# Optimization experiments

Measured on AMD Instinct MI355X. Metric: run time of the kernel, lower is better.

The kernel has to match this reference:

```python
"""One inference step of a hybrid decoder trunk (DEPTH layers, parallel head groups, Hymba-style).

Each layer:
  h = RMSNorm(x); proj = h @ w_in, whose columns are split between two head groups:
    (A) multi-scale causal pooling mixer: 4 channel groups with trailing windows 2/4/8/16
        (cumulative-sum form, mean over available positions minus the token itself),
        then a per-group linear map and a learned per-channel scale;
    (B) RWKV-7 time mixer: 16 heads of 64, token shift, data-dependent decay,
        generalised delta-rule matrix state S <- S diag(w) + (S a) b^T + v k^T, y = S r,
        per-head GroupNorm, r*k bonus term, output gate.
  x = x + concat(A, B) @ w_out
  x = x + SwiGLU(RMSNorm(x))
Final RMSNorm.

Inputs:
  x_prompt    (BATCH, SEQ, D_MODEL)          new sequences at positions 0..SEQ-1
  x_sample    (DEC_BATCH, DEC_SEQ, D_MODEL)  new tokens at positions PAST_LEN..PAST_LEN+DEC_SEQ-1
  state_pool  (DEPTH, DEC_BATCH, POOL_HIST, POOL_WIDTH)             last 15 pooling-mixer input rows
  state_shift (DEPTH, DEC_BATCH, SHIFT_WIDTH)                       last projected RWKV row (token shift)
  state_wkv   (DEPTH, DEC_BATCH, N_HEADS, HEAD_DIM, HEAD_DIM)       RWKV-7 matrix state [value, key]
  followed by the layer weights.
Outputs (tuple):
  y_prompt          (BATCH, SEQ, D_MODEL)
  y_sample          (DEC_BATCH, DEC_SEQ, D_MODEL)
  new_pool_prompt   (DEPTH, BATCH, POOL_HIST, POOL_WIDTH)
  new_shift_prompt  (DEPTH, BATCH, SHIFT_WIDTH)
  new_wkv_prompt    (DEPTH, BATCH, N_HEADS, HEAD_DIM, HEAD_DIM)
  new_pool_sample   (DEPTH, DEC_BATCH, POOL_HIST, POOL_WIDTH)
  new_shift_sample  (DEPTH, DEC_BATCH, SHIFT_WIDTH)
  new_wkv_sample    (DEPTH, DEC_BATCH, N_HEADS, HEAD_DIM, HEAD_DIM)
"""
import jax
import jax.numpy as jnp
from jax import lax

D_MODEL = 2048
BATCH = 4
SEQ = 2048
DEPTH = 1
DEC_BATCH = 128
DEC_SEQ = 1
PAST_LEN = 16384

MIX_WIDTH = D_MODEL
POOL_WIDTH = MIX_WIDTH // 2
RWKV_WIDTH = MIX_WIDTH - POOL_WIDTH
POOL_WINDOWS = (2, 4, 8, 16)
N_POOL_GROUPS = len(POOL_WINDOWS)
POOL_GROUP = POOL_WIDTH // N_POOL_GROUPS
POOL_HIST = max(POOL_WINDOWS) - 1
HEAD_DIM = 64
N_HEADS = RWKV_WIDTH // HEAD_DIM
DECAY_RANK = 64
AAA_RANK = 64
GATE_RANK = 160
SHIFT_WIDTH = 3 * RWKV_WIDTH + DECAY_RANK + AAA_RANK + GATE_RANK
PROJ_WIDTH = POOL_WIDTH + SHIFT_WIDTH
D_FF = ((8 * D_MODEL + 3 * 256 - 1) // (3 * 256)) * 256
RMS_EPS = 1e-6
GN_EPS = 64e-5
NORM_EPS_SQ = 1e-24


def rmsnorm(x, g):
    x32 = x.astype(jnp.float32)
    y = x32 * lax.rsqrt(jnp.mean(x32 * x32, axis=-1, keepdims=True) + RMS_EPS)
    return (y * g.astype(jnp.float32)).astype(x.dtype)


def pool_mixer(u, prev, start, w_pool, pool_scale):
    B, T, _ = u.shape
    full = jnp.concatenate([prev.astype(u.dtype), u], axis=1)
    cs = jnp.pad(jnp.cumsum(full.astype(jnp.float32), axis=1), ((0, 0), (1, 0), (0, 0)))
    pos = (start + jnp.arange(T)).astype(jnp.float32)
    end = POOL_HIST + 1
    means = []
    for g, w in enumerate(POOL_WINDOWS):
        c = slice(g * POOL_GROUP, (g + 1) * POOL_GROUP)
        s = cs[:, end:end + T, c] - cs[:, end - w:end - w + T, c]
        cnt = jnp.minimum(pos + 1.0, float(w))
        means.append(s / cnt[None, :, None])
    pooled = jnp.concatenate(means, axis=-1) - u.astype(jnp.float32)
    pooled = pooled.reshape(B, T, N_POOL_GROUPS, POOL_GROUP)
    out = jnp.einsum('btgc,gcd->btgd', pooled, w_pool.astype(jnp.float32))
    out = out.reshape(B, T, POOL_WIDTH) * pool_scale.astype(jnp.float32)
    return out, full[:, -POOL_HIST:]


def wkv_scan(state0, r, decay, k, v, aa, bb):
    def step(S, inp):
        r_t, w_t, k_t, v_t, a_t, b_t = inp
        Sa = jnp.einsum('bhvk,bhk->bhv', S, a_t)
        S = S * w_t[:, :, None, :] + Sa[..., None] * b_t[:, :, None, :] + v_t[..., None] * k_t[:, :, None, :]
        y = jnp.einsum('bhvk,bhk->bhv', S, r_t)
        return S, y
    xs = (jnp.moveaxis(r, 1, 0), jnp.moveaxis(decay, 1, 0), jnp.moveaxis(k, 1, 0),
          jnp.moveaxis(v, 1, 0), jnp.moveaxis(aa, 1, 0), jnp.moveaxis(bb, 1, 0))
    S, ys = lax.scan(step, state0, xs)
    return jnp.moveaxis(ys, 0, 1), S


def rwkv7_mixer(p, shift_prev, wkv_prev, mu_shift, w0, w2, a0, a2, g2, k_k, k_a, r_k, gn_w, gn_b):
    B, T, _ = p.shape
    C = RWKV_WIDTH
    f32 = jnp.float32
    p32 = p.astype(f32)
    p_prev = jnp.concatenate([shift_prev.astype(f32)[:, None, :], p32[:, :-1]], axis=1)
    pm = p32 + (p_prev - p32) * mu_shift.astype(f32)
    r = pm[..., :C]
    k = pm[..., C:2 * C]
    v = pm[..., 2 * C:3 * C]
    o = 3 * C
    wd = pm[..., o:o + DECAY_RANK]
    o = o + DECAY_RANK
    ad = pm[..., o:o + AAA_RANK]
    o = o + AAA_RANK
    gd = pm[..., o:o + GATE_RANK]
    w = -jax.nn.softplus(-(w0.astype(f32) + jnp.tanh(wd) @ w2.astype(f32))) - 0.5
    decay = jnp.exp(-jnp.exp(w))
    a = jax.nn.sigmoid(a0.astype(f32) + ad @ a2.astype(f32))
    gate = jax.nn.sigmoid(gd) @ g2.astype(f32)
    kk = (k * k_k.astype(f32)).reshape(B, T, N_HEADS, HEAD_DIM)
    kk = kk * lax.rsqrt(jnp.maximum(jnp.sum(kk * kk, axis=-1, keepdims=True), NORM_EPS_SQ))
    k = k * (1.0 + (a - 1.0) * k_a.astype(f32))
    rh = r.reshape(B, T, N_HEADS, HEAD_DIM)
    kh = k.reshape(B, T, N_HEADS, HEAD_DIM)
    vh = v.reshape(B, T, N_HEADS, HEAD_DIM)
    ah = a.reshape(B, T, N_HEADS, HEAD_DIM)
    dh = decay.reshape(B, T, N_HEADS, HEAD_DIM)
    y, wkv_new = wkv_scan(wkv_prev.astype(f32), rh, dh, kh, vh, -kk, kk * ah)
    mu = jnp.mean(y, axis=-1, keepdims=True)
    var = jnp.mean(jnp.square(y - mu), axis=-1, keepdims=True)
    yn = ((y - mu) * lax.rsqrt(var + GN_EPS)).reshape(B, T, C) * gn_w.astype(f32) + gn_b.astype(f32)
    bonus = jnp.sum(rh * kh * r_k.astype(f32), axis=-1, keepdims=True) * vh
    out = (yn + bonus.reshape(B, T, C)) * gate
    return out, p[:, -1], wkv_new


def mixer_block(x, pool_prev, shift_prev, wkv_prev, start, norm_mix, w_in, w_pool, pool_scale,
                mu_shift, w0, w2, a0, a2, g2, k_k, k_a, r_k, gn_w, gn_b, w_out):
    h = rmsnorm(x, norm_mix)
    proj = jnp.einsum('btd,de->bte', h, w_in)
    pool_out, pool_new = pool_mixer(proj[..., :POOL_WIDTH], pool_prev, start, w_pool, pool_scale)
    rwkv_out, shift_new, wkv_new = rwkv7_mixer(proj[..., POOL_WIDTH:], shift_prev, wkv_prev, mu_shift,
                                               w0, w2, a0, a2, g2, k_k, k_a, r_k, gn_w, gn_b)
    mix = jnp.concatenate([pool_out, rwkv_out], axis=-1).astype(x.dtype)
    x = x + jnp.einsum('btc,cd->btd', mix, w_out)
    return x, pool_new, shift_new, wkv_new.astype(wkv_prev.dtype)


def swiglu_ffn(x, norm_ffn, w_gate, w_up, w_down):
    h = rmsnorm(x, norm_ffn)
    u = jax.nn.silu(h @ w_gate) * (h @ w_up)
    return x + u @ w_down


def setup_inputs(seed: int = 0) -> dict:
    key = jax.random.key(seed)
    ks = list(jax.random.split(key, 32))

    def nrm(i, shape, scale):
        return scale * jax.random.normal(ks[i], shape, jnp.float32)

    C = RWKV_WIDTH
    n = jnp.arange(C, dtype=jnp.float32) / (C - 1)
    w0_base = -6.0 + 5.0 * n ** 0.85 + 0.5
    return {
        "x_prompt": nrm(0, (BATCH, SEQ, D_MODEL), 1.0),
        "x_sample": nrm(1, (DEC_BATCH, DEC_SEQ, D_MODEL), 1.0),
        "state_pool": nrm(2, (DEPTH, DEC_BATCH, POOL_HIST, POOL_WIDTH), 1.0),
        "state_shift": nrm(3, (DEPTH, DEC_BATCH, SHIFT_WIDTH), 1.0),
        "state_wkv": nrm(4, (DEPTH, DEC_BATCH, N_HEADS, HEAD_DIM, HEAD_DIM), 0.5),
        "norm_mix": 1.0 + nrm(5, (DEPTH, D_MODEL), 0.02),
        "w_in": nrm(6, (DEPTH, D_MODEL, PROJ_WIDTH), D_MODEL ** -0.5),
        "w_pool": nrm(7, (DEPTH, N_POOL_GROUPS, POOL_GROUP, POOL_GROUP), POOL_GROUP ** -0.5),
        "pool_scale": 1.0 + nrm(8, (DEPTH, POOL_WIDTH), 0.1),
        "mu_shift": jax.random.uniform(ks[9], (DEPTH, SHIFT_WIDTH), jnp.float32),
        "w0": w0_base[None, :] + nrm(10, (DEPTH, C), 0.1),
        "w2": nrm(11, (DEPTH, DECAY_RANK, C), 0.5 * DECAY_RANK ** -0.5),
        "a0": nrm(12, (DEPTH, C), 0.1),
        "a2": nrm(13, (DEPTH, AAA_RANK, C), AAA_RANK ** -0.5),
        "g2": nrm(14, (DEPTH, GATE_RANK, C), GATE_RANK ** -0.5),
        "k_k": 0.85 + nrm(15, (DEPTH, C), 0.02),
        "k_a": 1.0 + nrm(16, (DEPTH, C), 0.02),
        "r_k": nrm(17, (DEPTH, N_HEADS, HEAD_DIM), 0.1),
        "gn_w": 1.0 + nrm(18, (DEPTH, C), 0.02),
        "gn_b": nrm(19, (DEPTH, C), 0.02),
        "w_out": nrm(20, (DEPTH, MIX_WIDTH, D_MODEL), MIX_WIDTH ** -0.5),
        "norm_ffn": 1.0 + nrm(21, (DEPTH, D_MODEL), 0.02),
        "w_gate": nrm(22, (DEPTH, D_MODEL, D_FF), D_MODEL ** -0.5),
        "w_up": nrm(23, (DEPTH, D_MODEL, D_FF), D_MODEL ** -0.5),
        "w_down": nrm(24, (DEPTH, D_FF, D_MODEL), D_FF ** -0.5),
        "norm_final": 1.0 + nrm(25, (D_MODEL,), 0.02),
    }


def reference(x_prompt, x_sample, state_pool, state_shift, state_wkv, norm_mix, w_in, w_pool,
              pool_scale, mu_shift, w0, w2, a0, a2, g2, k_k, k_a, r_k, gn_w, gn_b, w_out,
              norm_ffn, w_gate, w_up, w_down, norm_final):
    def run_group(x, pool_st, shift_st, wkv_st, start):
        pools, shifts, wkvs = [], [], []
        for l in range(DEPTH):
            x, p_new, s_new, w_new = mixer_block(
                x, pool_st[l], shift_st[l], wkv_st[l], start, norm_mix[l], w_in[l], w_pool[l],
                pool_scale[l], mu_shift[l], w0[l], w2[l], a0[l], a2[l], g2[l], k_k[l], k_a[l],
                r_k[l], gn_w[l], gn_b[l], w_out[l])
            x = swiglu_ffn(x, norm_ffn[l], w_gate[l], w_up[l], w_down[l])
            pools.append(p_new)
            shifts.append(s_new)
            wkvs.append(w_new)
        return rmsnorm(x, norm_final), jnp.stack(pools), jnp.stack(shifts), jnp.stack(wkvs)

    B = x_prompt.shape[0]
    pool0 = jnp.zeros((DEPTH, B, POOL_HIST, POOL_WIDTH), x_prompt.dtype)
    shift0 = jnp.zeros((DEPTH, B, SHIFT_WIDTH), x_prompt.dtype)
    wkv0 = jnp.zeros((DEPTH, B, N_HEADS, HEAD_DIM, HEAD_DIM), state_wkv.dtype)
    y_prompt, new_pool_prompt, new_shift_prompt, new_wkv_prompt = run_group(x_prompt, pool0, shift0, wkv0, 0)
    y_sample, new_pool_sample, new_shift_sample, new_wkv_sample = run_group(
        x_sample, state_pool, state_shift, state_wkv, PAST_LEN)
    return (y_prompt, y_sample, new_pool_prompt, new_shift_prompt, new_wkv_prompt,
            new_pool_sample, new_shift_sample, new_wkv_sample)
```

## Files before the change

kernel.hip:

```cpp
#include <hip/hip_runtime.h>
#include <hip/hip_cooperative_groups.h>
#include <cstdio>
namespace cg = cooperative_groups;

#define LAS __attribute__((address_space(3)))
typedef unsigned short bf16_t;
typedef short bf16x8 __attribute__((ext_vector_type(8)));
typedef float f32x4 __attribute__((ext_vector_type(4)));
typedef float f32x2 __attribute__((ext_vector_type(2)));
typedef unsigned u32x4 __attribute__((ext_vector_type(4)));
typedef unsigned u32x2 __attribute__((ext_vector_type(2)));

constexpr int D = 2048, TT = 2048, MPR = 8192, MSA = 128, MV = 8320, MPAD = 8448;
constexpr int PW = 1024, SW = 3360, PJ = 4384, PJP = 4608, DFF = 5632, CW = 1024, NH = 16;
constexpr int NTHR = 512, LDS_BYTES = 131072 + 16, LDS_ST_OFF = 131072;
constexpr float RMS_EPS = 1e-6f, GN_EPS = 64e-5f;

constexpr size_t WS_WIN = 0;
constexpr size_t WS_WOUT = WS_WIN + (size_t)PJP * D * 2;
constexpr size_t WS_WGU = WS_WOUT + (size_t)D * D * 2;
constexpr size_t WS_WDN = WS_WGU + (size_t)2 * DFF * D * 2;
constexpr size_t WS_WPOOL = WS_WDN + (size_t)D * DFF * 2;
constexpr size_t WS_WLORA = WS_WPOOL + (size_t)4 * 256 * 256 * 2;
constexpr size_t WS_R1 = WS_WLORA + (size_t)3 * 1024 * 256 * 2;
// ... 265 lines not shown
        const int row0 = u.pm * 256 + wr * 64 + fr, col0 = coff + u.pn * 256 + wc * 32 + 8 * fq;
#pragma unroll
        for (int bj = 0; bj < 2; ++bj) {
            const int c = col0 + bj * 128;
            f32x4 s0, s1;
            if (MODE == 0) { s0 = vec ? *(const f32x4*)(vec + c) : (f32x4){1.f, 1.f, 1.f, 1.f}; s1 = vec ? *(const f32x4*)(vec + c + 4) : (f32x4){1.f, 1.f, 1.f, 1.f}; }
            else { s0 = *(const f32x4*)(vec + c); s1 = *(const f32x4*)(vec + c + 4); }
#pragma unroll
            for (int ai = 0; ai < 2; ++ai)
#pragma unroll
                for (int m = 0; m < 4; ++m) {
                    f32x4 v0 = acc[ai][bj][m][0], v1 = acc[ai][bj][m][1];
                    if (MODE == 0) { v0 = v0 * s0; v1 = v1 * s1; }
                    else {
#pragma unroll
                        for (int j = 0; j < 4; ++j) { v0[j] = sigmoidf_(v0[j] + s0[j]); v1[j] = sigmoidf_(v1[j] + s1[j]); } }
                    u32x4 w; w.x = pk_bf16(v0[0], v0[1]); w.y = pk_bf16(v0[2], v0[3]); w.z = pk_bf16(v1[0], v1[1]); w.w = pk_bf16(v1[2], v1[3]);
                    *(u32x4*)(O + (size_t)(row0 + ai * 128 + m * 16) * ldc + c) = w;
                }
        }
    }
};
struct EpiP3 {
    static constexpr bool PERM = true, AFTER_DRAIN = false;
    bf16_t* MixO; float* DecO; bf16_t* AO; bf16_t* GO; const float* pscale; const float* w0v; const float* a0v;
    __device__ __forceinline__ void operator()(const f32x4 (&acc)[2][2][4][2], const Unit& u, int wr, int wc, int fr, int fq) const {
        const bool pool = u.pn < 4; const int sgm = (u.pn - 4) >> 2;
        const int mode = pool ? 0 : (sgm == 0 ? 2 : (sgm == 1 ? 1 : 0)), ldc = pool ? D : CW;
        bf16_t* o0 = MixO; bf16_t* o1 = AO; bf16_t* o2 = GO; const float* v0 = pscale; const float* v1 = w0v; const float* v2 = a0v;
        asm volatile("" : "+s"(o0), "+s"(o1), "+s"(o2), "+s"(v0), "+s"(v1), "+s"(v2));
        bf16_t* Ob = pool ? o0 : (sgm == 1 ? o1 : o2); float* Of = DecO;
        const float* vec = pool ? v0 : (sgm == 0 ? v1 : (sgm == 1 ? v2 : (const float*)nullptr));
        const int row0 = u.pm * 256 + wr * 64 + fr, col0 = (pool ? u.pn * 256 : ((u.pn - 4) & 3) * 256) + wc * 32 + 8 * fq;
#pragma unroll
        for (int bj = 0; bj < 2; ++bj) {
            const int c = col0 + bj * 128;
            const f32x4 one = (f32x4){1.f, 1.f, 1.f, 1.f};
            const f32x4 s0 = vec ? *(const f32x4*)(vec + c) : one, s1 = vec ? *(const f32x4*)(vec + c + 4) : one;
#pragma unroll
            for (int ai = 0; ai < 2; ++ai)
#pragma unroll
                for (int m = 0; m < 4; ++m) {
                    const int row = row0 + ai * 128 + m * 16;
                    f32x4 v0 = acc[ai][bj][m][0], v1 = acc[ai][bj][m][1];
                    if (mode == 0) { v0 = v0 * s0; v1 = v1 * s1; }
                    else if (mode == 1) {
#pragma unroll
                        for (int j = 0; j < 4; ++j) { v0[j] = sigmoidf_(v0[j] + s0[j]); v1[j] = sigmoidf_(v1[j] + s1[j]); } }
                    else {
                        v0 = v0 + s0; v1 = v1 + s1;
#pragma unroll
                        for (int j = 0; j < 4; ++j) {
                            v0[j] = __expf(-0.60653066f * sigmoidf_(v0[j])); v1[j] = __expf(-0.60653066f * sigmoidf_(v1[j])); }
                    }
                    if (mode == 2) { if (row < MV) { float* p = Of + (size_t)row * ldc + c; *(f32x4*)p = v0; *(f32x4*)(p + 4) = v1; } }
                    else { u32x4 w; w.x = pk_bf16(v0[0], v0[1]); w.y = pk_bf16(v0[2], v0[3]); w.z = pk_bf16(v1[0], v1[1]); w.w = pk_bf16(v1[2], v1[3]);
                        *(u32x4*)(Ob + (size_t)row * ldc + c) = w; }
                }
        }
    }
};
struct EpiDecay {
    static constexpr bool PERM = false, AFTER_DRAIN = false;
    float* O; const float* w0;
    __device__ __forceinline__ void operator()(const f32x4 (&acc)[2][2][4][2], const Unit& u, int wr, int wc, int fr, int fq) const {
        const int row0 = u.pm * 256 + wr * 64 + fr, col0 = u.pn * 256 + wc * 32 + 4 * fq;
#pragma unroll
        for (int bj = 0; bj < 2; ++bj)
#pragma unroll
            for (int n = 0; n < 2; ++n) {
                const int c = col0 + bj * 128 + n * 16; const f32x4 b = *(const f32x4*)(w0 + c);
#pragma unroll
                for (int ai = 0; ai < 2; ++ai)
#pragma unroll
                    for (int m = 0; m < 4; ++m) {
                        const int row = row0 + ai * 128 + m * 16; f32x4 v = acc[ai][bj][m][n] + b, o;
#pragma unroll
                        for (int j = 0; j < 4; ++j) { const float z = -v[j]; const float sp = fmaxf(z, 0.f) + __logf(1.0f + __expf(-fabsf(z))); o[j] = __expf(-__expf(-sp - 0.5f)); }
                        if (row < MV) *(f32x4*)(O + (size_t)row * CW + c) = o;
                    }
            }
    }
};
struct EpiOut {
    static constexpr bool PERM = false, AFTER_DRAIN = false;
    const float* xp; const float* xs; float* out; bf16_t* h2; const float* g; float* rowsq;
    __device__ __forceinline__ void operator()(const f32x4 (&acc)[2][2][4][2], const Unit& u, int wr, int wc, int fr, int fq) const {
        const int row0 = u.pm * 256 + wr * 64 + fr, col0 = u.pn * 256 + wc * 32 + 4 * fq;
#pragma unroll
        for (int ai = 0; ai < 2; ++ai)
#pragma unroll
            for (int m = 0; m < 4; ++m) {
                const int row = row0 + ai * 128 + m * 16; const bool ok = row < MV;
                const float* xr = row < MPR ? xp + (size_t)row * D : xs + (size_t)(ok ? row - MPR : 0) * D;
                float s = 0.f;
#pragma unroll
                for (int bj = 0; bj < 2; ++bj)
#pragma unroll
                    for (int n = 0; n < 2; ++n) {
                        const int c = col0 + bj * 128 + n * 16;
                        f32x4 x1 = acc[ai][bj][m][n];
                        if (ok) { x1 = x1 + *(const f32x4*)(xr + c); *(f32x4*)(out + (size_t)row * D + c) = x1; }
                        s += (x1[0] * x1[0] + x1[1] * x1[1]) + (x1[2] * x1[2] + x1[3] * x1[3]);
                        const f32x4 gg = *(const f32x4*)(g + c); const f32x4 hv = x1 * gg;
                        u32x2 w; w.x = pk_bf16(hv[0], hv[1]); w.y = pk_bf16(hv[2], hv[3]);
                        *(u32x2*)(h2 + (size_t)row * D + c) = w;
                    }
                s += __shfl_xor(s, 16); s += __shfl_xor(s, 32);
                if (ok && fq == 0) unsafeAtomicAdd(rowsq + row, s);
            }
    }
};
struct EpiGU {
    static constexpr bool PERM = true, AFTER_DRAIN = false;
    bf16_t* U; const float* rowsq;
    __device__ __forceinline__ void operator()(const f32x4 (&acc)[2][2][4][2], const Unit& u, int wr, int wc, int fr, int fq) const {
        const int row0 = u.pm * 256 + wr * 64 + fr, col0 = u.pn * 128 + wc * 32 + 8 * fq;
#pragma unroll
        for (int ai = 0; ai < 2; ++ai)
#pragma unroll
            for (int m = 0; m < 4; ++m) {
                const int row = row0 + ai * 128 + m * 16;
                const float rstd = rsqrtf(rowsq[row] * (1.0f / D) + RMS_EPS);
                f32x4 o[2];
#pragma unroll
                for (int n = 0; n < 2; ++n)
#pragma unroll
                    for (int j = 0; j < 4; ++j) { const float gt = acc[ai][0][m][n][j] * rstd, up = acc[ai][1][m][n][j] * rstd; o[n][j] = gt * sigmoidf_(gt) * up; }
                u32x4 w; w.x = pk_bf16(o[0][0], o[0][1]); w.y = pk_bf16(o[0][2], o[0][3]); w.z = pk_bf16(o[1][0], o[1][1]); w.w = pk_bf16(o[1][2], o[1][3]);
                *(u32x4*)(U + (size_t)row * DFF + col0) = w;
            }
    }
};
struct EpiDown {
    static constexpr bool PERM = false, AFTER_DRAIN = false;
    float* out;
    __device__ __forceinline__ void operator()(const f32x4 (&acc)[2][2][4][2], const Unit& u, int wr, int wc, int fr, int fq) const {
        const int row0 = u.pm * 256 + wr * 64 + fr, col0 = u.pn * 256 + wc * 32 + 4 * fq;
#pragma unroll
        for (int ai = 0; ai < 2; ++ai)
#pragma unroll
            for (int m = 0; m < 4; ++m) {
                const int row = row0 + ai * 128 + m * 16;
#pragma unroll
                for (int bj = 0; bj < 2; ++bj)
#pragma unroll
                    for (int n = 0; n < 2; ++n) {
                        const int c = col0 + bj * 128 + n * 16; float* p = out + (size_t)row * D + c;
                        *(f32x4*)p = acc[ai][bj][m][n] + *(const f32x4*)p;
                    }
            }
    }
};
struct EpiDownNorm {
    static constexpr bool PERM = false, AFTER_DRAIN = true;
    float* out; float* rowsq; unsigned* cnt; const float* g;
    __device__ __forceinline__ void operator()(f32x4 (&acc)[2][2][4][2], const Unit& u, int wr, int wc, int fr, int fq) const {
        const int row0 = u.pm * 256 + wr * 64 + fr, col0 = u.pn * 256 + wc * 32 + 4 * fq;
        float chk = 0.f;
#pragma unroll
        for (int ai = 0; ai < 2; ++ai)
#pragma unroll
            for (int m = 0; m < 4; ++m) {
                const int row = row0 + ai * 128 + m * 16; float s = 0.f;
#pragma unroll
                for (int bj = 0; bj < 2; ++bj)
#pragma unroll
                    for (int n = 0; n < 2; ++n) {
                        const f32x4 x2 = acc[ai][bj][m][n] + *(const f32x4*)(out + (size_t)row * D + col0 + bj * 128 + n * 16); acc[ai][bj][m][n] = x2;
                        s += (x2[0] * x2[0] + x2[1] * x2[1]) + (x2[2] * x2[2] + x2[3] * x2[3]);
                    }
                s += __shfl_xor(s, 16); s += __shfl_xor(s, 32);
                if (fq == 0) chk += unsafeAtomicAdd(rowsq + row, s);
            }
        asm volatile("s_waitcnt vmcnt(0)" :: "v"(chk) : "memory");
        unsigned* pc = cnt + 64 * u.pm;
        if ((threadIdx.x & 63) == 0) __hip_atomic_fetch_add(pc, 1u, __ATOMIC_RELAXED, __HIP_MEMORY_SCOPE_AGENT);
        { unsigned spins = 0; while (__hip_atomic_load(pc, __ATOMIC_RELAXED, __HIP_MEMORY_SCOPE_AGENT) < 64u) { __builtin_amdgcn_s_sleep(2); if (++spins > (1u << 22)) break; } }
        __builtin_amdgcn_fence(__ATOMIC_ACQUIRE, "agent");
        asm volatile("s_waitcnt vmcnt(0)" ::: "memory");
#pragma unroll
        for (int ai = 0; ai < 2; ++ai)
#pragma unroll
            for (int m = 0; m < 4; ++m) {
                const int row = row0 + ai * 128 + m * 16;
                const float rstd = rsqrtf(__hip_atomic_load(rowsq + row, __ATOMIC_RELAXED, __HIP_MEMORY_SCOPE_AGENT) * (1.0f / D) + RMS_EPS);
#pragma unroll
                for (int bj = 0; bj < 2; ++bj)
#pragma unroll
                    for (int n = 0; n < 2; ++n) { const int c = col0 + bj * 128 + n * 16; *(f32x4*)(out + (size_t)row * D + c) = acc[ai][bj][m][n] * rstd * *(const f32x4*)(g + c); }
            }
    }
};
struct EpiPartial {
    static constexpr bool PERM = false, AFTER_DRAIN = false;
    float* buf;
    __device__ __forceinline__ void operator()(const f32x4 (&acc)[2][2][4][2], const Unit& u, int wr, int wc, int fr, int fq) const {
        const int col0 = u.pn * 256 + wc * 32 + 4 * fq;
#pragma unroll
        for (int m = 0; m < 4; ++m) {
            const int lrow = wr * 64 + m * 16 + fr;
            float* p = buf + ((size_t)u.ks * MSA + lrow) * D + col0;
#pragma unroll
            for (int bj = 0; bj < 2; ++bj)
#pragma unroll
                for (int n = 0; n < 2; ++n) *(f32x4*)(p + bj * 128 + n * 16) = acc[0][bj][m][n];
        }
    }
};

template <int RM> __device__ __forceinline__ int rowmap(int n) { return RM == 0 ? n : (RM == 1 ? ((n >> 7) * 256 + (n & 127)) : ((n >> 7) * 256 + 128 + (n & 127))); }
template <int RM>
__device__ __forceinline__ void transpose_bf16(const float* src, int Ksrc, int Nsrc, int ld, bf16_t* dst, int Kdst, int Ndst, int rot, int vgw, int gws) {
    const int lane = threadIdx.x & 63, gw = (vgw + rot) % gws;
    const int nn = Ndst / 64, ntile = nn * (Kdst / 64);
    for (int t = gw; t < ntile; t += gws) {
        const int k0 = (t / nn) * 64, n = (t % nn) * 64 + lane;
        const bool nok = n < Nsrc;
        const float* sp = src + (nok ? n : 0);
        float v[64];
        const float mskn = nok ? 1.f : 0.f;
#pragma unroll
        for (int j = 0; j < 64; ++j) { const int k = k0 + j; v[j] = sp[(size_t)(k < Ksrc ? k : Ksrc - 1) * ld]; }
// ... 42 lines not shown
    const float* norm_mix = P.in[5]; const float* w_in = P.in[6]; const float* w_pool = P.in[7]; const float* pool_scale = P.in[8]; const float* mu_shift = P.in[9];
    const float* w0 = P.in[10]; const float* w2 = P.in[11]; const float* a0 = P.in[12]; const float* a2 = P.in[13]; const float* g2 = P.in[14];
    const float* k_k = P.in[15]; const float* k_a = P.in[16]; const float* r_k = P.in[17]; const float* gn_w = P.in[18]; const float* gn_b = P.in[19];
    const float* w_out = P.in[20]; const float* norm_ffn = P.in[21]; const float* w_gate = P.in[22]; const float* w_up = P.in[23]; const float* w_down = P.in[24]; const float* norm_final = P.in[25];
    bf16_t* WinT = (bf16_t*)(ws + WS_WIN); bf16_t* WoutT = (bf16_t*)(ws + WS_WOUT); bf16_t* WguT = (bf16_t*)(ws + WS_WGU); bf16_t* WdnT = (bf16_t*)(ws + WS_WDN);
    bf16_t* WpoolT = (bf16_t*)(ws + WS_WPOOL); bf16_t* WloraT = (bf16_t*)(ws + WS_WLORA);
    bf16_t* Hb = (bf16_t*)(ws + WS_R1); bf16_t* Xb = (bf16_t*)(ws + WS_R1); bf16_t* H2 = (bf16_t*)(ws + WS_R1);
    bf16_t* Proj = (bf16_t*)(ws + WS_PROJ); bf16_t* Ub = (bf16_t*)(ws + WS_PROJ); bf16_t* Ab = (bf16_t*)(ws + WS_A); bf16_t* Gb = (bf16_t*)(ws + WS_GATE);
    bf16_t* Mix = (bf16_t*)(ws + WS_MIX); float* rowsq1 = (float*)(ws + WS_ROWSQ); float* rowsq2 = rowsq1 + MPAD; unsigned* pcnt = (unsigned*)(ws + WS_PCNT); float* Bonus = (float*)(ws + WS_BONUS);
    unsigned* barctr = (unsigned*)(ws + WS_BAR);
    float* Yb = out + SCR_Y; float* Dec = out + SCR_DEC;
    float* Part6 = (float*)(ws + WS_A);
    float* Part8 = (float*)(ws + WS_R1);
    { LAS unsigned* st0 = (LAS unsigned*)(lds + LDS_ST_OFF); if (threadIdx.x < 2) st0[threadIdx.x] = 0u; }
    __syncthreads();
    const XcdBarrier xbar = xcd_barrier_post(barctr, (volatile LAS unsigned*)(lds + LDS_ST_OFF));
#ifndef P3SEL
#define P3SEL 15
#endif
#ifndef PHASE_MASK
#define PHASE_MASK 0x3ff
#endif
#define IN(k) (((PHASE_MASK >> (k)) & 1) && (!P.multi || P.phase == (k)))
#define SEAM() do { if (!P.multi) xcd_barrier(xbar); } while (0)

    if (IN(0)) {
        PHASE_IDS
        transpose_bf16<0>(w_in, D, PJ, PJ, WinT, D, PJP, 0, gwave, gwaves);
        for (int g = 0; g < 4; ++g) transpose_bf16<0>(w_pool + (size_t)g * 65536, 256, 256, 256, WpoolT + (size_t)g * 65536, 256, 256, 1280 + g * 16, gwave, gwaves);
        transpose_bf16<0>(w2, 64, CW, CW, WloraT, 256, CW, 1344, gwave, gwaves);
        transpose_bf16<0>(a2, 64, CW, CW, WloraT + (size_t)CW * 256, 256, CW, 1408, gwave, gwaves);
        transpose_bf16<0>(g2, 160, CW, CW, WloraT + (size_t)2 * CW * 256, 256, CW, 1472, gwave, gwaves);
        for (int i = gtid; i < 2 * MPAD; i += gthreads) rowsq1[i] = 0.f;
        for (int m = gwave; m < MPAD; m += gwaves) {
            bf16_t* hr = Hb + (size_t)m * D;
            if (m < MV) {
                const float* xr = m < MPR ? x_prompt + (size_t)m * D : x_sample + (size_t)(m - MPR) * D;
                f32x4 v[8]; float s = 0.f;
#pragma unroll
                for (int i = 0; i < 8; ++i) v[i] = *(const f32x4*)(xr + (i * 64 + lane) * 4);
#pragma unroll
                for (int i = 0; i < 8; ++i) s += (v[i][0] * v[i][0] + v[i][1] * v[i][1]) + (v[i][2] * v[i][2] + v[i][3] * v[i][3]);
                s = wsum(s); const float rstd = rsqrtf(s * (1.0f / D) + RMS_EPS);
#pragma unroll
                for (int i = 0; i < 8; ++i) { const int c = (i * 64 + lane) * 4; const f32x4 gg = *(const f32x4*)(norm_mix + c); const f32x4 o = v[i] * rstd * gg;
                    u32x2 w; w.x = pk_bf16(o[0], o[1]); w.y = pk_bf16(o[2], o[3]); *(u32x2*)(hr + c) = w; }
            } else {
#pragma unroll
                for (int i = 0; i < 8; ++i) *(u32x2*)(hr + (i * 64 + lane) * 4) = (u32x2){0u, 0u};
            }
        }
    }
    if (P.multi == 2) cg::this_grid().sync();
    SEAM();

    if (IN(1)) {
        PHASE_IDS
        pg8::Gemm g{Hb, WinT, D, D, D}; pg8::StaticOrder S; S.init(MPAD, PJP, G, bid);
        EpiBf16<0> E{Proj, PJP, 0, nullptr};
        pg8::gemm_phase(lds, g, S, E);
    }
    SEAM();

    if (IN(2)) {
        PHASE_IDS
        for (int rb = bid; rb < MPR / 16; rb += G) {
            const int b = rb >> 7, t0 = (rb & 127) * 16, c = tid * 2, gq = tid >> 7;
            if (gq == 0) pool_block_prompt<2>(Proj, Xb, b, t0, c);
            else if (gq == 1) pool_block_prompt<4>(Proj, Xb, b, t0, c);
            else if (gq == 2) pool_block_prompt<8>(Proj, Xb, b, t0, c);
            else pool_block_prompt<16>(Proj, Xb, b, t0, c);
        }
        for (int b = bid; b < MSA; b += G) {
            const int c = tid * 2, W = 2 << (tid >> 7);
            const unsigned v = *(const unsigned*)(Proj + (size_t)(MPR + b) * PJP + c); const float ux = bf2f(v & 0xffffu), uy = bf2f(v >> 16);
            f32x2 pr[15];
#pragma unroll
            for (int j = 0; j < 15; ++j) pr[j] = *(const f32x2*)(state_pool + ((size_t)b * 15 + j) * PW + c);
// ... 152 lines not shown
                LAS float* rec_ = bufp_ + (pw * NPS + i_) * REC; \
                rec_[lane] = -kk_; rec_[64 + lane] = bv_; rec_[128 + lane] = d_; rec_[192 + lane] = kt_; rec_[256 + lane] = d_ * r_; rec_[320 + lane] = v_; \
                if (lane == 0) { rec_[384] = br_; rec_[385] = krs_; if (q == 0) Bonus[(size_t)(b * TT + t0_ + i_) * NH + h] = bon_; } } } while (0)
              SCAN_LOAD(0, 0); SCAN_LOAD(1, 1);
              SCAN_PRODUCE(0, 0); SCAN_LOAD(2, 0);
              WG_BAR();
              static_assert((TT / TB) % PD == 0 && PD == 2, "block loop is unrolled by PD = 2");
              for (int blk0 = 0; blk0 < TT / TB; blk0 += PD) {
#define SCAN_ITER(D_, SET) do { const int blk = blk0 + (D_); if (blk + 1 < TT / TB) { SCAN_PRODUCE(blk + 1, SET); if (blk + 1 + PD < TT / TB) SCAN_LOAD(blk + 1 + PD, SET); } WG_BAR(); } while (0)
                SCAN_ITER(0, 1); SCAN_ITER(1, 0);
#undef SCAN_ITER
              }
            }
#undef SCAN_LOAD
#undef SCAN_PRODUCE
        }
        __syncthreads();
        LAS float* wl = ldf + wave * 512;
        for (int p = gwave; p < MSA * NH; p += gwaves) {
            const int b = p >> 4, h = p & 15, m = MPR + b, ch = h * 64 + lane;
            const bf16_t* pp = Proj + (size_t)m * PJP + PW + ch; const float* sp = state_shift + (size_t)b * SW + ch;
            const float rc = bf2f(pp[0]), kc = bf2f(pp[CW]), vc = bf2f(pp[2 * CW]);
            const float r = rc + (sp[0] - rc) * mu_shift[ch], k = kc + (sp[CW] - kc) * mu_shift[CW + ch], v = vc + (sp[2 * CW] - vc) * mu_shift[2 * CW + ch];
            const float d = Dec[(size_t)m * CW + ch], a = bf2f(Ab[(size_t)m * CW + ch]);
            const float kkr = k * k_k[ch]; const float n2 = wsum(kkr * kkr); const float kk = kkr * rsqrtf(fmaxf(n2, 1e-24f));
            const float kt = k * (1.0f + (a - 1.0f) * k_a[ch]);
            const float bon = wsum(r * kt * r_k[ch]);
            wl[lane] = -kk; wl[64 + lane] = kk * a; wl[128 + lane] = d; wl[192 + lane] = kt; wl[256 + lane] = r; wl[320 + lane] = v;
            asm volatile("s_waitcnt lgkmcnt(0)" ::: "memory");
            const int kq = lane & 15, r4 = lane >> 4;
            const f32x4 av = *(const LAS f32x4*)(wl + kq * 4), bv = *(const LAS f32x4*)(wl + 64 + kq * 4), dw = *(const LAS f32x4*)(wl + 128 + kq * 4);
            const f32x4 ktv = *(const LAS f32x4*)(wl + 192 + kq * 4), rv = *(const LAS f32x4*)(wl + 256 + kq * 4);
            const float* sin_ = state_wkv + (size_t)(b * NH + h) * 4096; float* sout = out + OUT_WKVS + (size_t)(b * NH + h) * 4096;
#pragma unroll 4
            for (int j = 0; j < 16; ++j) {
                const int row = r4 + 4 * j; f32x4 Sv = *(const f32x4*)(sin_ + row * 64 + kq * 4);
                float da = (Sv[0] * av[0] + Sv[1] * av[1]) + (Sv[2] * av[2] + Sv[3] * av[3]); da = red16(da);
                const float vv = wl[320 + row];
                Sv = Sv * dw + da * bv + vv * ktv;
                *(f32x4*)(sout + row * 64 + kq * 4) = Sv;
                float dy = (Sv[0] * rv[0] + Sv[1] * rv[1]) + (Sv[2] * rv[2] + Sv[3] * rv[3]); dy = red16(dy);
                if (kq == 0) wl[384 + row] = dy;
            }
            asm volatile("s_waitcnt lgkmcnt(0)" ::: "memory");
            const float y = wl[384 + lane];
            const float mean = wsum(y) * (1.0f / 64.0f); const float dl = y - mean; const float var = wsum(dl * dl) * (1.0f / 64.0f);
            const float yn = dl * rsqrtf(var + GN_EPS) * gn_w[ch] + gn_b[ch];
            const float o = (yn + bon * v) * bf2f(Gb[(size_t)m * CW + ch]);
            Mix[(size_t)m * D + PW + ch] = (bf16_t)f2bf(o);
            asm volatile("s_waitcnt lgkmcnt(0)" ::: "memory");
        }
    }
    SEAM();

    if (IN(5)) {
        PHASE_IDS
        { pg8::Gemm g{Mix, WoutT, D, D, 256}; pg8::SplitKOrder S{8, KS6, 32, 256, G, (bid + G - 192 % G) % G};
          EpiPartial E{Part6}; pg8::gemm_phase(lds, g, S, E); }
        {
            const int half = gwave & 1, ch0 = half * 512 + lane * 8, h = ch0 >> 6;
            const f32x4 mu0 = *(const f32x4*)(mu_shift + 2 * CW + ch0), mu1 = *(const f32x4*)(mu_shift + 2 * CW + ch0 + 4);
            const f32x4 gw0 = *(const f32x4*)(gn_w + ch0), gw1 = *(const f32x4*)(gn_w + ch0 + 4), gb0 = *(const f32x4*)(gn_b + ch0), gb1 = *(const f32x4*)(gn_b + ch0 + 4);
            for (int it0 = gwave; it0 < MPR * 2; it0 += 2 * gwaves) {
                f32x4 y0[2], y1[2]; u32x4 vc[2], vp[2], gt[2]; float bon[2]; int mm[2]; bool val[2];
#pragma unroll
                for (int u = 0; u < 2; ++u) {
                    const int it = it0 + u * gwaves; val[u] = it < MPR * 2; const int m = val[u] ? (it >> 1) : 0; mm[u] = m;
                    const int mprev = (m & (TT - 1)) ? m - 1 : m;
                    y0[u] = *(const f32x4*)(Yb + (size_t)m * CW + ch0); y1[u] = *(const f32x4*)(Yb + (size_t)m * CW + ch0 + 4);
                    vc[u] = *(const u32x4*)(Proj + (size_t)m * PJP + PW + 2 * CW + ch0); vp[u] = *(const u32x4*)(Proj + (size_t)mprev * PJP + PW + 2 * CW + ch0);
                    gt[u] = *(const u32x4*)(Gb + (size_t)m * CW + ch0); bon[u] = Bonus[(size_t)m * NH + h];
                }
#pragma unroll
                for (int u = 0; u < 2; ++u) {
                    const int m = mm[u]; const float fm = (m & (TT - 1)) == 0 ? 0.f : 1.f;
                    float y[8] = {y0[u][0], y0[u][1], y0[u][2], y0[u][3], y1[u][0], y1[u][1], y1[u][2], y1[u][3]};
                    float s = ((y[0] + y[1]) + (y[2] + y[3])) + ((y[4] + y[5]) + (y[6] + y[7])); s = red8(s);
                    const float mean = s * (1.0f / 64.0f); float q2 = 0.f;
#pragma unroll
                    for (int j = 0; j < 8; ++j) { y[j] -= mean; q2 += y[j] * y[j]; }
                    q2 = red8(q2); const float rstd = rsqrtf(q2 * (1.0f / 64.0f) + GN_EPS);
                    unsigned ow[4];
#pragma unroll
                    for (int j2 = 0; j2 < 4; ++j2) {
                        float o2[2];
#pragma unroll
                        for (int e = 0; e < 2; ++e) {
                            const int j = j2 * 2 + e; const unsigned cw = vc[u][j2], pw_ = vp[u][j2], gw_ = gt[u][j2];
                            const float c_ = e ? bf2f(cw >> 16) : bf2f(cw & 0xffffu), p_ = fm * (e ? bf2f(pw_ >> 16) : bf2f(pw_ & 0xffffu)), g_ = e ? bf2f(gw_ >> 16) : bf2f(gw_ & 0xffffu);
                            const float mu_ = j < 4 ? mu0[j & 3] : mu1[j & 3], gnw = j < 4 ? gw0[j & 3] : gw1[j & 3], gnb = j < 4 ? gb0[j & 3] : gb1[j & 3];
                            const float v = c_ + (p_ - c_) * mu_;
                            o2[e] = (y[j] * rstd * gnw + gnb + bon[u] * v) * g_;
                        }
                        ow[j2] = pk_bf16(o2[0], o2[1]);
                    }
                    if (val[u]) *(u32x4*)(Mix + (size_t)m * D + PW + ch0) = (u32x4){ow[0], ow[1], ow[2], ow[3]};
                }
            }
        }
    }
    SEAM();

    if (IN(6)) {
        PHASE_IDS
        pg8::Gemm g{Mix, WoutT, D, D, D}; pg8::StaticOrder S; S.init(MPR, D, G, bid);
        EpiOut E{x_prompt, x_sample, out, H2, norm_ffn, rowsq1};
        pg8::gemm_phase(lds, g, S, E);
        for (int r = gwave; r < MSA; r += gwaves) {
            const int row = MPR + r; float s = 0.f;
#pragma unroll
            for (int i = 0; i < 8; ++i) {
                const int c = (i * 64 + lane) * 4; f32x4 x1 = *(const f32x4*)(x_sample + (size_t)r * D + c);
#pragma unroll
                for (int ks = 0; ks < KS6; ++ks) x1 = x1 + *(const f32x4*)(Part6 + ((size_t)ks * MSA + r) * D + c);
                *(f32x4*)(out + (size_t)row * D + c) = x1;
                s += (x1[0] * x1[0] + x1[1] * x1[1]) + (x1[2] * x1[2] + x1[3] * x1[3]);
                const f32x4 hv = x1 * *(const f32x4*)(norm_ffn + c);
                u32x2 w; w.x = pk_bf16(hv[0], hv[1]); w.y = pk_bf16(hv[2], hv[3]); *(u32x2*)(H2 + (size_t)row * D + c) = w;
            }
            s = wsum(s); if (lane == 0) rowsq1[row] = s;
        }
    }
    SEAM();

    if (IN(7)) {
        PHASE_IDS
        pg8::Gemm g{H2, WguT, D, D, D}; pg8::StaticOrder S; S.init(MPAD, 2 * DFF, G, bid);
        EpiGU E{Ub, rowsq1};
        pg8::gemm_phase(lds, g, S, E);
    }
    SEAM();

    if (IN(8)) {
        PHASE_IDS
        if (G == 256) { pg8::Gemm g{Ub, WdnT, DFF, DFF, DFF}; pg8::StaticOrder S; S.init(MPR, D, G, bid);
          EpiDownNorm E{out, rowsq2, pcnt, norm_final}; pg8::gemm_phase(lds, g, S, E); }
        else { pg8::Gemm g{Ub, WdnT, DFF, DFF, DFF}; pg8::StaticOrder S; S.init(MPR, D, G, bid);
          EpiDown E{out}; pg8::gemm_phase(lds, g, S, E); }
        { pg8::Gemm g{Ub, WdnT, DFF, DFF, 512}; pg8::SplitKOrder S{8, KS8, 32, 512, G, bid};
          EpiPartial E{Part8}; pg8::gemm_phase(lds, g, S, E); }
    }
    SEAM();

    if (IN(9)) {
        PHASE_IDS
        for (int row = (G == 256 ? MPR : 0) + gwave; row < MV; row += gwaves) {
            float* p = out + (size_t)row * D; f32x4 v[8]; float s = 0.f;
#pragma unroll
            for (int i = 0; i < 8; ++i) v[i] = *(const f32x4*)(p + (i * 64 + lane) * 4);
            if (row >= MPR) {
#pragma unroll
                for (int i = 0; i < 8; ++i)
#pragma unroll
// ... 47 lines not shown
```

Before: 1.257 ms.

## Hoist and prefetch epilogue loads, widen RWKV post-pass unroll, split sample rows

Several small latency-hiding changes across phases. GEMM epilogues hoist per-column scale/gain vectors and per-row rowsq loads ahead of their loops, and software-prefetch the next row's residual values. The RWKV decode step preloads all 16 state vectors at once. The prompt RWKV post-pass processes 4 rows per iteration instead of 2, and the sample-row residual pass is split across 8 waves per row with atomic accumulation of row sums. Together these raise register pressure and add atomics on the sample path in exchange for more memory-level parallelism.

```diff
diff --git a/kernel.hip b/kernel.hip
--- a/kernel.hip
+++ b/kernel.hip
@@ -321,11 +321,14 @@
         bf16_t* Ob = pool ? o0 : (sgm == 1 ? o1 : o2); float* Of = DecO;
         const float* vec = pool ? v0 : (sgm == 0 ? v1 : (sgm == 1 ? v2 : (const float*)nullptr));
         const int row0 = u.pm * 256 + wr * 64 + fr, col0 = (pool ? u.pn * 256 : ((u.pn - 4) & 3) * 256) + wc * 32 + 8 * fq;
+        const f32x4 one = (f32x4){1.f, 1.f, 1.f, 1.f};
+        f32x4 sv[2][2];
+#pragma unroll
+        for (int bj = 0; bj < 2; ++bj) { sv[bj][0] = vec ? *(const f32x4*)(vec + col0 + bj * 128) : one; sv[bj][1] = vec ? *(const f32x4*)(vec + col0 + bj * 128 + 4) : one; }
 #pragma unroll
         for (int bj = 0; bj < 2; ++bj) {
             const int c = col0 + bj * 128;
-            const f32x4 one = (f32x4){1.f, 1.f, 1.f, 1.f};
-            const f32x4 s0 = vec ? *(const f32x4*)(vec + c) : one, s1 = vec ? *(const f32x4*)(vec + c + 4) : one;
+            const f32x4 s0 = sv[bj][0], s1 = sv[bj][1];
 #pragma unroll
             for (int ai = 0; ai < 2; ++ai)
 #pragma unroll
@@ -376,28 +379,42 @@
     const float* xp; const float* xs; float* out; bf16_t* h2; const float* g; float* rowsq;
     __device__ __forceinline__ void operator()(const f32x4 (&acc)[2][2][4][2], const Unit& u, int wr, int wc, int fr, int fq) const {
         const int row0 = u.pm * 256 + wr * 64 + fr, col0 = u.pn * 256 + wc * 32 + 4 * fq;
-#pragma unroll
-        for (int ai = 0; ai < 2; ++ai)
-#pragma unroll
-            for (int m = 0; m < 4; ++m) {
-                const int row = row0 + ai * 128 + m * 16; const bool ok = row < MV;
-                const float* xr = row < MPR ? xp + (size_t)row * D : xs + (size_t)(ok ? row - MPR : 0) * D;
-                float s = 0.f;
-#pragma unroll
-                for (int bj = 0; bj < 2; ++bj)
-#pragma unroll
-                    for (int n = 0; n < 2; ++n) {
-                        const int c = col0 + bj * 128 + n * 16;
-                        f32x4 x1 = acc[ai][bj][m][n];
-                        if (ok) { x1 = x1 + *(const f32x4*)(xr + c); *(f32x4*)(out + (size_t)row * D + c) = x1; }
-                        s += (x1[0] * x1[0] + x1[1] * x1[1]) + (x1[2] * x1[2] + x1[3] * x1[3]);
-                        const f32x4 gg = *(const f32x4*)(g + c); const f32x4 hv = x1 * gg;
-                        u32x2 w; w.x = pk_bf16(hv[0], hv[1]); w.y = pk_bf16(hv[2], hv[3]);
-                        *(u32x2*)(h2 + (size_t)row * D + c) = w;
-                    }
-                s += __shfl_xor(s, 16); s += __shfl_xor(s, 32);
-                if (ok && fq == 0) unsafeAtomicAdd(rowsq + row, s);
-            }
+        f32x4 gg[2][2];
+#pragma unroll
+        for (int bj = 0; bj < 2; ++bj)
+#pragma unroll
+            for (int n = 0; n < 2; ++n) gg[bj][n] = *(const f32x4*)(g + col0 + bj * 128 + n * 16);
+        f32x4 xv[2][2], xn[2][2];
+#define EPIOUT_LOAD(DST, IDX) do { const int row_ = row0 + ((IDX) >> 2) * 128 + ((IDX) & 3) * 16; const bool ok_ = row_ < MV; \
+            const float* xr_ = row_ < MPR ? xp + (size_t)row_ * D : xs + (size_t)(ok_ ? row_ - MPR : 0) * D; \
+            _Pragma("unroll") for (int bj = 0; bj < 2; ++bj) _Pragma("unroll") for (int n = 0; n < 2; ++n) DST[bj][n] = *(const f32x4*)(xr_ + col0 + bj * 128 + n * 16); } while (0)
+        EPIOUT_LOAD(xv, 0);
+#pragma unroll
+        for (int idx = 0; idx < 8; ++idx) {
+            const int ai = idx >> 2, m = idx & 3;
+            if (idx + 1 < 8) EPIOUT_LOAD(xn, idx + 1);
+            const int row = row0 + ai * 128 + m * 16; const bool ok = row < MV;
+            float s = 0.f;
+#pragma unroll
+            for (int bj = 0; bj < 2; ++bj)
+#pragma unroll
+                for (int n = 0; n < 2; ++n) {
+                    const int c = col0 + bj * 128 + n * 16;
+                    f32x4 x1 = acc[ai][bj][m][n];
+                    if (ok) { x1 = x1 + xv[bj][n]; *(f32x4*)(out + (size_t)row * D + c) = x1; }
+                    s += (x1[0] * x1[0] + x1[1] * x1[1]) + (x1[2] * x1[2] + x1[3] * x1[3]);
+                    const f32x4 hv = x1 * gg[bj][n];
+                    u32x2 w; w.x = pk_bf16(hv[0], hv[1]); w.y = pk_bf16(hv[2], hv[3]);
+                    *(u32x2*)(h2 + (size_t)row * D + c) = w;
+                }
+            s += __shfl_xor(s, 16); s += __shfl_xor(s, 32);
+            if (ok && fq == 0) unsafeAtomicAdd(rowsq + row, s);
+#pragma unroll
+            for (int bj = 0; bj < 2; ++bj)
+#pragma unroll
+                for (int n = 0; n < 2; ++n) xv[bj][n] = xn[bj][n];
+        }
+#undef EPIOUT_LOAD
     }
 };
 struct EpiGU {
@@ -405,12 +422,17 @@
     bf16_t* U; const float* rowsq;
     __device__ __forceinline__ void operator()(const f32x4 (&acc)[2][2][4][2], const Unit& u, int wr, int wc, int fr, int fq) const {
         const int row0 = u.pm * 256 + wr * 64 + fr, col0 = u.pn * 128 + wc * 32 + 8 * fq;
+        float rs[2][4];
+#pragma unroll
+        for (int ai = 0; ai < 2; ++ai)
+#pragma unroll
+            for (int m = 0; m < 4; ++m) rs[ai][m] = rowsq[row0 + ai * 128 + m * 16];
 #pragma unroll
         for (int ai = 0; ai < 2; ++ai)
 #pragma unroll
             for (int m = 0; m < 4; ++m) {
                 const int row = row0 + ai * 128 + m * 16;
-                const float rstd = rsqrtf(rowsq[row] * (1.0f / D) + RMS_EPS);
+                const float rstd = rsqrtf(rs[ai][m] * (1.0f / D) + RMS_EPS);
                 f32x4 o[2];
 #pragma unroll
                 for (int n = 0; n < 2; ++n)
@@ -447,37 +469,56 @@
     __device__ __forceinline__ void operator()(f32x4 (&acc)[2][2][4][2], const Unit& u, int wr, int wc, int fr, int fq) const {
         const int row0 = u.pm * 256 + wr * 64 + fr, col0 = u.pn * 256 + wc * 32 + 4 * fq;
         float chk = 0.f;
-#pragma unroll
-        for (int ai = 0; ai < 2; ++ai)
-#pragma unroll
-            for (int m = 0; m < 4; ++m) {
-                const int row = row0 + ai * 128 + m * 16; float s = 0.f;
-#pragma unroll
-                for (int bj = 0; bj < 2; ++bj)
-#pragma unroll
-                    for (int n = 0; n < 2; ++n) {
-                        const f32x4 x2 = acc[ai][bj][m][n] + *(const f32x4*)(out + (size_t)row * D + col0 + bj * 128 + n * 16); acc[ai][bj][m][n] = x2;
-                        s += (x2[0] * x2[0] + x2[1] * x2[1]) + (x2[2] * x2[2] + x2[3] * x2[3]);
-                    }
-                s += __shfl_xor(s, 16); s += __shfl_xor(s, 32);
-                if (fq == 0) chk += unsafeAtomicAdd(rowsq + row, s);
-            }
+        f32x4 xv[2][2], xn[2][2];
+#define EPIDN_LOAD(DST, IDX) do { const float* xr_ = out + (size_t)(row0 + ((IDX) >> 2) * 128 + ((IDX) & 3) * 16) * D + col0; \
+            _Pragma("unroll") for (int bj = 0; bj < 2; ++bj) _Pragma("unroll") for (int n = 0; n < 2; ++n) DST[bj][n] = *(const f32x4*)(xr_ + bj * 128 + n * 16); } while (0)
+        EPIDN_LOAD(xv, 0);
+#pragma unroll
+        for (int idx = 0; idx < 8; ++idx) {
+            const int ai = idx >> 2, m = idx & 3;
+            if (idx + 1 < 8) EPIDN_LOAD(xn, idx + 1);
+            const int row = row0 + ai * 128 + m * 16; float s = 0.f;
+#pragma unroll
+            for (int bj = 0; bj < 2; ++bj)
+#pragma unroll
+                for (int n = 0; n < 2; ++n) {
+                    const f32x4 x2 = acc[ai][bj][m][n] + xv[bj][n]; acc[ai][bj][m][n] = x2;
+                    s += (x2[0] * x2[0] + x2[1] * x2[1]) + (x2[2] * x2[2] + x2[3] * x2[3]);
+                }
+            s += __shfl_xor(s, 16); s += __shfl_xor(s, 32);
+            if (fq == 0) chk += unsafeAtomicAdd(rowsq + row, s);
+#pragma unroll
+            for (int bj = 0; bj < 2; ++bj)
+#pragma unroll
+                for (int n = 0; n < 2; ++n) xv[bj][n] = xn[bj][n];
+        }
+#undef EPIDN_LOAD
         asm volatile("s_waitcnt vmcnt(0)" :: "v"(chk) : "memory");
         unsigned* pc = cnt + 64 * u.pm;
         if ((threadIdx.x & 63) == 0) __hip_atomic_fetch_add(pc, 1u, __ATOMIC_RELAXED, __HIP_MEMORY_SCOPE_AGENT);
+        f32x4 gg[2][2];
+#pragma unroll
+        for (int bj = 0; bj < 2; ++bj)
+#pragma unroll
+            for (int n = 0; n < 2; ++n) gg[bj][n] = *(const f32x4*)(g + col0 + bj * 128 + n * 16);
         { unsigned spins = 0; while (__hip_atomic_load(pc, __ATOMIC_RELAXED, __HIP_MEMORY_SCOPE_AGENT) < 64u) { __builtin_amdgcn_s_sleep(2); if (++spins > (1u << 22)) break; } }
         __builtin_amdgcn_fence(__ATOMIC_ACQUIRE, "agent");
         asm volatile("s_waitcnt vmcnt(0)" ::: "memory");
+        float rs[2][4];
+#pragma unroll
+        for (int ai = 0; ai < 2; ++ai)
+#pragma unroll
+            for (int m = 0; m < 4; ++m) rs[ai][m] = __hip_atomic_load(rowsq + row0 + ai * 128 + m * 16, __ATOMIC_RELAXED, __HIP_MEMORY_SCOPE_AGENT);
 #pragma unroll
         for (int ai = 0; ai < 2; ++ai)
 #pragma unroll
             for (int m = 0; m < 4; ++m) {
                 const int row = row0 + ai * 128 + m * 16;
-                const float rstd = rsqrtf(__hip_atomic_load(rowsq + row, __ATOMIC_RELAXED, __HIP_MEMORY_SCOPE_AGENT) * (1.0f / D) + RMS_EPS);
+                const float rstd = rsqrtf(rs[ai][m] * (1.0f / D) + RMS_EPS);
 #pragma unroll
                 for (int bj = 0; bj < 2; ++bj)
 #pragma unroll
-                    for (int n = 0; n < 2; ++n) { const int c = col0 + bj * 128 + n * 16; *(f32x4*)(out + (size_t)row * D + c) = acc[ai][bj][m][n] * rstd * *(const f32x4*)(g + c); }
+                    for (int n = 0; n < 2; ++n) { const int c = col0 + bj * 128 + n * 16; *(f32x4*)(out + (size_t)row * D + c) = acc[ai][bj][m][n] * rstd * gg[bj][n]; }
             }
     }
 };
@@ -586,6 +627,9 @@
         transpose_bf16<0>(a2, 64, CW, CW, WloraT + (size_t)CW * 256, 256, CW, 1408, gwave, gwaves);
         transpose_bf16<0>(g2, 160, CW, CW, WloraT + (size_t)2 * CW * 256, 256, CW, 1472, gwave, gwaves);
         for (int i = gtid; i < 2 * MPAD; i += gthreads) rowsq1[i] = 0.f;
+        f32x4 gmix[8];
+#pragma unroll
+        for (int i = 0; i < 8; ++i) gmix[i] = *(const f32x4*)(norm_mix + (i * 64 + lane) * 4);
         for (int m = gwave; m < MPAD; m += gwaves) {
             bf16_t* hr = Hb + (size_t)m * D;
             if (m < MV) {
@@ -597,7 +641,7 @@
                 for (int i = 0; i < 8; ++i) s += (v[i][0] * v[i][0] + v[i][1] * v[i][1]) + (v[i][2] * v[i][2] + v[i][3] * v[i][3]);
                 s = wsum(s); const float rstd = rsqrtf(s * (1.0f / D) + RMS_EPS);
 #pragma unroll
-                for (int i = 0; i < 8; ++i) { const int c = (i * 64 + lane) * 4; const f32x4 gg = *(const f32x4*)(norm_mix + c); const f32x4 o = v[i] * rstd * gg;
+                for (int i = 0; i < 8; ++i) { const int c = (i * 64 + lane) * 4; const f32x4 o = v[i] * rstd * gmix[i];
                     u32x2 w; w.x = pk_bf16(o[0], o[1]); w.y = pk_bf16(o[2], o[3]); *(u32x2*)(hr + c) = w; }
             } else {
 #pragma unroll
@@ -816,9 +860,13 @@
             const f32x4 av = *(const LAS f32x4*)(wl + kq * 4), bv = *(const LAS f32x4*)(wl + 64 + kq * 4), dw = *(const LAS f32x4*)(wl + 128 + kq * 4);
             const f32x4 ktv = *(const LAS f32x4*)(wl + 192 + kq * 4), rv = *(const LAS f32x4*)(wl + 256 + kq * 4);
             const float* sin_ = state_wkv + (size_t)(b * NH + h) * 4096; float* sout = out + OUT_WKVS + (size_t)(b * NH + h) * 4096;
-#pragma unroll 4
+            f32x4 Sall[16];
+#pragma unroll
+            for (int j = 0; j < 16; ++j) Sall[j] = *(const f32x4*)(sin_ + (r4 + 4 * j) * 64 + kq * 4);
+            const float gnw_ = gn_w[ch], gnb_ = gn_b[ch], gate_ = bf2f(Gb[(size_t)m * CW + ch]);
+#pragma unroll
             for (int j = 0; j < 16; ++j) {
-                const int row = r4 + 4 * j; f32x4 Sv = *(const f32x4*)(sin_ + row * 64 + kq * 4);
+                const int row = r4 + 4 * j; f32x4 Sv = Sall[j];
                 float da = (Sv[0] * av[0] + Sv[1] * av[1]) + (Sv[2] * av[2] + Sv[3] * av[3]); da = red16(da);
                 const float vv = wl[320 + row];
                 Sv = Sv * dw + da * bv + vv * ktv;
@@ -829,8 +877,8 @@
             asm volatile("s_waitcnt lgkmcnt(0)" ::: "memory");
             const float y = wl[384 + lane];
             const float mean = wsum(y) * (1.0f / 64.0f); const float dl = y - mean; const float var = wsum(dl * dl) * (1.0f / 64.0f);
-            const float yn = dl * rsqrtf(var + GN_EPS) * gn_w[ch] + gn_b[ch];
-            const float o = (yn + bon * v) * bf2f(Gb[(size_t)m * CW + ch]);
+            const float yn = dl * rsqrtf(var + GN_EPS) * gnw_ + gnb_;
+            const float o = (yn + bon * v) * gate_;
             Mix[(size_t)m * D + PW + ch] = (bf16_t)f2bf(o);
             asm volatile("s_waitcnt lgkmcnt(0)" ::: "memory");
         }
@@ -845,10 +893,10 @@
             const int half = gwave & 1, ch0 = half * 512 + lane * 8, h = ch0 >> 6;
             const f32x4 mu0 = *(const f32x4*)(mu_shift + 2 * CW + ch0), mu1 = *(const f32x4*)(mu_shift + 2 * CW + ch0 + 4);
             const f32x4 gw0 = *(const f32x4*)(gn_w + ch0), gw1 = *(const f32x4*)(gn_w + ch0 + 4), gb0 = *(const f32x4*)(gn_b + ch0), gb1 = *(const f32x4*)(gn_b + ch0 + 4);
-            for (int it0 = gwave; it0 < MPR * 2; it0 += 2 * gwaves) {
-                f32x4 y0[2], y1[2]; u32x4 vc[2], vp[2], gt[2]; float bon[2]; int mm[2]; bool val[2];
-#pragma unroll
-                for (int u = 0; u < 2; ++u) {
+            for (int it0 = gwave; it0 < MPR * 2; it0 += 4 * gwaves) {
+                f32x4 y0[4], y1[4]; u32x4 vc[4], vp[4], gt[4]; float bon[4]; int mm[4]; bool val[4];
+#pragma unroll
+                for (int u = 0; u < 4; ++u) {
                     const int it = it0 + u * gwaves; val[u] = it < MPR * 2; const int m = val[u] ? (it >> 1) : 0; mm[u] = m;
                     const int mprev = (m & (TT - 1)) ? m - 1 : m;
                     y0[u] = *(const f32x4*)(Yb + (size_t)m * CW + ch0); y1[u] = *(const f32x4*)(Yb + (size_t)m * CW + ch0 + 4);
@@ -856,7 +904,7 @@
                     gt[u] = *(const u32x4*)(Gb + (size_t)m * CW + ch0); bon[u] = Bonus[(size_t)m * NH + h];
                 }
 #pragma unroll
-                for (int u = 0; u < 2; ++u) {
+                for (int u = 0; u < 4; ++u) {
                     const int m = mm[u]; const float fm = (m & (TT - 1)) == 0 ? 0.f : 1.f;
                     float y[8] = {y0[u][0], y0[u][1], y0[u][2], y0[u][3], y1[u][0], y1[u][1], y1[u][2], y1[u][3]};
                     float s = ((y[0] + y[1]) + (y[2] + y[3])) + ((y[4] + y[5]) + (y[6] + y[7])); s = red8(s);
@@ -890,19 +938,18 @@
         pg8::Gemm g{Mix, WoutT, D, D, D}; pg8::StaticOrder S; S.init(MPR, D, G, bid);
         EpiOut E{x_prompt, x_sample, out, H2, norm_ffn, rowsq1};
         pg8::gemm_phase(lds, g, S, E);
-        for (int r = gwave; r < MSA; r += gwaves) {
-            const int row = MPR + r; float s = 0.f;
-#pragma unroll
-            for (int i = 0; i < 8; ++i) {
-                const int c = (i * 64 + lane) * 4; f32x4 x1 = *(const f32x4*)(x_sample + (size_t)r * D + c);
-#pragma unroll
-                for (int ks = 0; ks < KS6; ++ks) x1 = x1 + *(const f32x4*)(Part6 + ((size_t)ks * MSA + r) * D + c);
-                *(f32x4*)(out + (size_t)row * D + c) = x1;
-                s += (x1[0] * x1[0] + x1[1] * x1[1]) + (x1[2] * x1[2] + x1[3] * x1[3]);
-                const f32x4 hv = x1 * *(const f32x4*)(norm_ffn + c);
-                u32x2 w; w.x = pk_bf16(hv[0], hv[1]); w.y = pk_bf16(hv[2], hv[3]); *(u32x2*)(H2 + (size_t)row * D + c) = w;
-            }
-            s = wsum(s); if (lane == 0) rowsq1[row] = s;
+        for (int it = gwave; it < MSA * 8; it += gwaves) {
+            const int r = it >> 3, c = ((it & 7) * 64 + lane) * 4, row = MPR + r;
+            f32x4 x1 = *(const f32x4*)(x_sample + (size_t)r * D + c); f32x4 pp[KS6];
+#pragma unroll
+            for (int ks = 0; ks < KS6; ++ks) pp[ks] = *(const f32x4*)(Part6 + ((size_t)ks * MSA + r) * D + c);
+            const f32x4 gv = *(const f32x4*)(norm_ffn + c);
+#pragma unroll
+            for (int ks = 0; ks < KS6; ++ks) x1 = x1 + pp[ks];
+            *(f32x4*)(out + (size_t)row * D + c) = x1;
+            const f32x4 hv = x1 * gv; u32x2 w; w.x = pk_bf16(hv[0], hv[1]); w.y = pk_bf16(hv[2], hv[3]); *(u32x2*)(H2 + (size_t)row * D + c) = w;
+            const float sq = wsum((x1[0] * x1[0] + x1[1] * x1[1]) + (x1[2] * x1[2] + x1[3] * x1[3]));
+            if (lane == 0) unsafeAtomicAdd(rowsq1 + row, sq);
         }
     }
     SEAM();
```

Result: faster. 1.219 ms, median of 2 (-3.1%).
